# Kernel tuning notes

Hardware: AMD Instinct MI355X
Metric: run time of the kernel (lower is better)

The kernel has to match this reference:

```python
import math
import jax
import jax.numpy as jnp
from jax import lax

D_MODEL = 1024
BATCH = 8
SEQ = 2048
DEPTH = 4

GRID_W = 64
CTX_LEN = 256
N_EVEN = (DEPTH + 1) // 2
N_ODD = DEPTH // 2
N_MOD = 9
DEEPNORM_ALPHA = (2.0 * DEPTH) ** 0.25
DEEPNORM_BETA = (8.0 * DEPTH) ** -0.25
LN_EPS = 1e-5
RMS_EPS = 1e-6
MACARON_WEIGHT = 0.5
FFN_HIDDEN = ((8 * D_MODEL // 3 + 255) // 256) * 256

HYENA_WIDTH = D_MODEL // 2
HYENA_ORDER = 2
HYENA_FILTERS = HYENA_ORDER - 1
HYENA_PROJ = (HYENA_ORDER + 1) * HYENA_WIDTH
HYENA_BANDS = 16
HYENA_EMB = 1 + 2 * HYENA_BANDS
HYENA_FILTER_HIDDEN = 64
HYENA_FAST_DECAY = 0.3
HYENA_SLOW_DECAY = 1.5
HYENA_TARGET = 1e-2

GLA_WIDTH = D_MODEL - HYENA_WIDTH
GLA_HEADS = 4
GLA_DV = GLA_WIDTH // GLA_HEADS
GLA_DK = GLA_DV // 2
GLA_QK = GLA_HEADS * GLA_DK
GLA_RANK = 16
GLA_TAU = 16.0
GLA_CHUNK = 64
EVEN_SIZES = (HYENA_PROJ, GLA_QK, GLA_QK, GLA_WIDTH, GLA_WIDTH, GLA_RANK, GLA_RANK)
EVEN_IN = HYENA_PROJ + 2 * GLA_QK + 2 * GLA_WIDTH + 2 * GLA_RANK

ATTN_HEAD_DIM = 128
ATTN_Q_HEADS = D_MODEL // ATTN_HEAD_DIM
ATTN_KV_HEADS = 2
ATTN_GROUP = ATTN_Q_HEADS // ATTN_KV_HEADS
ATTN_BLOCK = 128
ATTN_Q_WIDTH = ATTN_Q_HEADS * ATTN_HEAD_DIM
ATTN_KV_WIDTH = ATTN_KV_HEADS * ATTN_HEAD_DIM
ODD_IN = ATTN_Q_WIDTH + 2 * ATTN_KV_WIDTH
ROPE_THETA = 10000.0
ROPE_AXIS_PAIRS = ATTN_HEAD_DIM // 4


def layer_norm(x, g, b):
    xf = x.astype(jnp.float32)
    mu = jnp.mean(xf, -1, keepdims=True)
    var = jnp.mean(jnp.square(xf - mu), -1, keepdims=True)
    return ((xf - mu) * lax.rsqrt(var + LN_EPS) * g + b).astype(x.dtype)


def rms_norm(x, g):
    xf = x.astype(jnp.float32)
    return (xf * lax.rsqrt(jnp.mean(xf * xf, -1, keepdims=True) + RMS_EPS) * g).astype(x.dtype)


def mod_input(z, mm, slot):
    return z * (1.0 + mm[:, 3 * slot + 1]) + mm[:, 3 * slot]


def gated_post_norm(z, y, mm, slot, g, b):
    return layer_norm(DEEPNORM_ALPHA * z + mm[:, 3 * slot + 2] * y, g, b)


def swiglu(h, w1, w2):
    gate, up = jnp.split(h @ w1, 2, axis=-1)
    return (jax.nn.silu(gate) * up) @ w2


def ffn_sublayer(z, mm, slot, w1, w2, g, b):
    y = MACARON_WEIGHT * swiglu(mod_input(z, mm, slot), w1, w2)
    return gated_post_norm(z, y, mm, slot, g, b)


def split_sizes(t, sizes):
    idx, acc = [], 0
    for s in sizes[:-1]:
        acc += s
        idx.append(acc)
    return jnp.split(t, idx, axis=-1)


def short_conv3(u, w, b):
    up = jnp.pad(u, ((0, 0), (1, 1), (0, 0)))
    return up[:, :-2] * w[0] + up[:, 1:-1] * w[1] + up[:, 2:] * w[2] + b


def hyena_filter_spectrum(length, w1, b1, fr1, w2, b2, fr2, w3, b3):
    f32 = jnp.float32
    n = jnp.arange(length, dtype=f32)[:, None]
    t = jnp.linspace(0.0, 1.0, length, dtype=f32)[:, None]
    bands = jnp.linspace(1e-4, HYENA_BANDS - 1, HYENA_BANDS, dtype=f32)[None, :]
    ang = 2.0 * math.pi * n * bands / length
    feats = jnp.concatenate([t, jnp.cos(ang), -jnp.sin(ang)], axis=-1)
    h = jnp.sin(fr1.astype(f32) * (feats @ w1.astype(f32) + b1.astype(f32)))
    h = jnp.sin(fr2.astype(f32) * (h @ w2.astype(f32) + b2.astype(f32)))
    h = (h @ w3.astype(f32) + b3.astype(f32)).reshape(length, HYENA_FILTERS, 2, HYENA_WIDTH)
    max_decay = math.log(HYENA_TARGET) / HYENA_FAST_DECAY
    min_decay = math.log(HYENA_TARGET) / HYENA_SLOW_DECAY
    deltas = jnp.abs(jnp.linspace(min_decay, max_decay, HYENA_WIDTH, dtype=f32))
    h = h * jnp.exp(-t[:, :, None, None] * deltas)
    h_fwd, h_bwd = h[:, :, 0], h[:, :, 1]
    k = jnp.concatenate([h_fwd, jnp.zeros_like(h_fwd[:1]), jnp.flip(h_bwd[1:], axis=0)], axis=0)
    k = k * lax.rsqrt(jnp.sum(jnp.square(k), axis=0, keepdims=True) + 1e-6)
    return jnp.fft.rfft(k, axis=0)


def fft_long_conv(z, k_hat, skip):
    L = z.shape[1]
    z_hat = jnp.fft.rfft(z.astype(jnp.float32), n=2 * L, axis=1)
    y = jnp.fft.irfft(z_hat * k_hat, n=2 * L, axis=1)[:, :L]
    return (y + z.astype(jnp.float32) * skip).astype(z.dtype)


def hyena_mix(u, k_hat, conv_w, conv_b, skip):
    parts = jnp.split(short_conv3(u, conv_w, conv_b), HYENA_ORDER + 1, axis=-1)
    z = parts[0]
    for n in range(HYENA_FILTERS):
        z = fft_long_conv(z * parts[n + 1], k_hat[:, n], skip[n])
    return z * parts[HYENA_ORDER]


def gla_chunked(q, k, v, log_a, s0):
    f32 = jnp.float32
    Bn, L, H, _ = q.shape
    n = L // GLA_CHUNK

    def chunks(t):
        return t.reshape(Bn, n, GLA_CHUNK, H, t.shape[-1]).astype(f32)

    qc, kc, vc, gc = chunks(q), chunks(k), chunks(v), chunks(log_a)
    b = jnp.cumsum(gc, axis=2)
    b_last = b[:, :, -1:]
    q_in = qc * jnp.exp(b)
    k_in = kc * jnp.exp(-b)
    k_st = kc * jnp.exp(b_last - b)
    mask = jnp.tril(jnp.ones((GLA_CHUNK, GLA_CHUNK), dtype=bool))
    att = jnp.where(mask, jnp.einsum('bnchd,bnshd->bnhcs', q_in, k_in), 0.0)
    o_intra = jnp.einsum('bnhcs,bnshe->bnche', att, vc)
    ds = jnp.einsum('bnchd,bnche->nbhde', k_st, vc)
    decay = jnp.moveaxis(jnp.exp(b_last[:, :, 0]), 1, 0)

    def step(s, inp):
        dec, d = inp
        return dec[..., None] * s + d, s

    s_final, s_before = lax.scan(step, s0.astype(f32), (decay, ds))
    o_inter = jnp.einsum('bnchd,nbhde->bnche', q_in, s_before)
    o = (o_intra + o_inter).reshape(Bn, L, H, v.shape[-1])
    return o.astype(v.dtype), s_final


def gla_reverse(q, k, v, log_a, s0):
    o, s = gla_chunked(jnp.flip(q, 1), jnp.flip(k, 1), jnp.flip(v, 1), jnp.flip(log_a, 1), s0)
    return jnp.flip(o, 1), s


def even_mixer(a, ac, w_in, w_out, conv_w, conv_b, f_w1, f_b1, f_fr1, f_w2, f_b2, f_fr2, f_w3, f_b3,
               skip, gate_up, gate_b, norm_g, need_ctx):

    def project(z):
        Bn, L = z.shape[:2]
        hy, q, k, v, g, af, ab = split_sizes(z @ w_in, EVEN_SIZES)

        def heads(t, d):
            return t.reshape(Bn, L, GLA_HEADS, d)

        def log_gate(lo, j):
            return heads(jax.nn.log_sigmoid((lo @ gate_up[j] + gate_b[j]).astype(jnp.float32)) / GLA_TAU, GLA_DK)

        return (hy, heads(q, GLA_DK) * GLA_DK ** -0.5, heads(k, GLA_DK), heads(v, GLA_DV), g,
                log_gate(af, 0), log_gate(ab, 1))

    def hyena(hy):
        k_hat = hyena_filter_spectrum(hy.shape[1], f_w1, f_b1, f_fr1, f_w2, f_b2, f_fr2, f_w3, f_b3)
        return hyena_mix(hy, k_hat, conv_w, conv_b, skip)

    def gla_merge(o, g):
        Bn, L = g.shape[:2]
        return rms_norm(o, norm_g).reshape(Bn, L, GLA_WIDTH) * jax.nn.silu(g)

    hy, q, k, v, g, lf, lb = project(a)
    hyc, qc, kc, vc, gc, lfc, lbc = project(ac)
    s0 = jnp.zeros((ac.shape[0], GLA_HEADS, GLA_DK, GLA_DV), jnp.float32)
    oc_f, sc_f = gla_chunked(qc, kc, vc, lfc, s0)
    oc_b, sc_b = gla_reverse(qc, kc, vc, lbc, s0)
    o_f, _ = gla_chunked(q, k, v, lf, sc_f)
    o_b, _ = gla_reverse(q, k, v, lb, sc_b)
    y = jnp.concatenate([hyena(hy), gla_merge(o_f + o_b, g)], axis=-1) @ w_out
    yc = jnp.concatenate([hyena(hyc), gla_merge(oc_f + oc_b, gc)], axis=-1) @ w_out if need_ctx else None
    return y, yc


def rope_axis(x, ang):
    c = jnp.cos(ang)[None, :, None, :]
    s = jnp.sin(ang)[None, :, None, :]
    x1, x2 = jnp.split(x.astype(jnp.float32), 2, axis=-1)
    return jnp.concatenate([x1 * c - x2 * s, x2 * c + x1 * s], axis=-1)


def rope_2d(x, ang_r, ang_c):
    xr, xc = jnp.split(x, 2, axis=-1)
    return jnp.concatenate([rope_axis(xr, ang_r), rope_axis(xc, ang_c)], axis=-1).astype(x.dtype)


def gqa_attend(q, k, v):
    Bn, Lq = q.shape[:2]
    qg = q.reshape(Bn, Lq, ATTN_KV_HEADS, ATTN_GROUP, ATTN_HEAD_DIM)
    s = jnp.einsum('bqkgd,bskd->bkgqs', qg, k, preferred_element_type=jnp.float32) * ATTN_HEAD_DIM ** -0.5
    p = jax.nn.softmax(s, axis=-1).astype(v.dtype)
    o = jnp.einsum('bkgqs,bskd->bqkgd', p, v)
    return o.reshape(Bn, Lq, ATTN_Q_WIDTH)


def odd_mixer(a, ac, w_in, w_out, q_norm, k_norm, ang_r, ang_c, need_ctx):
    def project(z):
        Bn, L = z.shape[:2]
        q, k, v = jnp.split(z @ w_in, [ATTN_Q_WIDTH, ATTN_Q_WIDTH + ATTN_KV_WIDTH], axis=-1)
        q = rms_norm(q.reshape(Bn, L, ATTN_Q_HEADS, ATTN_HEAD_DIM), q_norm)
        k = rms_norm(k.reshape(Bn, L, ATTN_KV_HEADS, ATTN_HEAD_DIM), k_norm)
        return q, k, v.reshape(Bn, L, ATTN_KV_HEADS, ATTN_HEAD_DIM)

    q, k, v = project(a)
    q, k = rope_2d(q, ang_r, ang_c), rope_2d(k, ang_r, ang_c)
    qc, kc, vc = project(ac)
    k_all = jnp.concatenate([k, kc], axis=1)
    v_all = jnp.concatenate([v, vc], axis=1)
    Bn, S = a.shape[:2]
    q_blocks = q.reshape(Bn, S // ATTN_BLOCK, ATTN_BLOCK, ATTN_Q_HEADS, ATTN_HEAD_DIM).swapaxes(0, 1)
    o = lax.map(lambda qb: gqa_attend(qb, k_all, v_all), q_blocks)
    y = o.swapaxes(0, 1).reshape(Bn, S, ATTN_Q_WIDTH) @ w_out
    yc = gqa_attend(qc, kc, vc) @ w_out if need_ctx else None
    return y, yc


def setup_inputs(seed: int = 0) -> dict:
    key = jax.random.key(seed)
    ks = iter(jax.random.split(key, 48))
    f32 = jnp.float32
    D = D_MODEL

    def nrm(shape, scale):
# ... rest of the reference not shown
```

## Files before the change

### kernel.hip

```cpp
#include <hip/hip_runtime.h>
#include <hip/hip_cooperative_groups.h>
#include <cstdio>
#include <cstdint>
#include <cmath>
namespace cg = cooperative_groups;

constexpr int DM = 1024, NBATCH = 8, SEQ = 2048, CTXL = 256;
constexpr int R_LAT = NBATCH * SEQ, R_CTX = NBATCH * CTXL, R_ALL = R_LAT + R_CTX;
constexpr int FH = 2816, EIN = 3104, EINP = 3328, OIN = 1536, NMODC = 9216;
constexpr float ALPHA = 1.681792830507429f;
constexpr float LN_EPS = 1e-5f, RMS_EPS = 1e-6f;
constexpr int NPHASES = 48;

constexpr size_t al256(size_t x) { return (x + 255) / 256 * 256; }
constexpr size_t WS_WT1 = 0;
constexpr size_t WS_WT2 = WS_WT1 + 8ull * 5632 * 1024 * 2;
constexpr size_t WS_WEI = WS_WT2 + 8ull * 1024 * 2816 * 2;
constexpr size_t WS_WEO = WS_WEI + 2ull * EINP * 1024 * 2;
constexpr size_t WS_WAI = WS_WEO + 2ull * 1024 * 1024 * 2;
constexpr size_t WS_WAO = WS_WAI + 2ull * OIN * 1024 * 2;
constexpr size_t WS_MODV = WS_WAO + 2ull * 1024 * 1024 * 2;
constexpr size_t WS_KFL = WS_MODV + al256(4ull * 9 * NMODC * 4);
constexpr size_t WS_KFC = WS_KFL + 2ull * 2 * 512 * 2048 * 4;
constexpr size_t WS_H = WS_KFC + 2ull * 2 * 512 * 256 * 4;
constexpr size_t WS_A = WS_H + (size_t)R_ALL * 1024 * 4;
constexpr size_t WS_U = WS_A + (size_t)R_ALL * 1024 * 2;
constexpr size_t WS_ACT = WS_U;
constexpr size_t WS_PROJ = WS_U;
constexpr size_t WS_MIX = WS_PROJ + (size_t)R_ALL * EINP * 2;
constexpr size_t WS_GLO = WS_MIX + (size_t)R_ALL * 1024 * 2;
constexpr size_t WS_X = WS_GLO + (size_t)R_ALL * 32 * 4;
constexpr size_t WS_P2 = WS_X;
constexpr size_t WS_ZTL = WS_P2 + (size_t)R_ALL * 512 * 2;
constexpr size_t WS_ZTC = WS_ZTL + 512ull * 8 * 2048 * 2;
constexpr size_t WS_DS = WS_ZTC + 512ull * 8 * 256 * 2;
constexpr size_t WS_DEC = WS_DS + 64ull * 36 * 8192 * 4;
constexpr size_t WS_SB = WS_DEC + 64ull * 36 * 64 * 4;
constexpr size_t WS_END_E = WS_SB + 64ull * 36 * 8192 * 2;
constexpr size_t WS_QB = WS_X;
constexpr size_t WS_KB = WS_QB + (size_t)R_ALL * 1024 * 2;
constexpr size_t WS_VB = WS_KB + 8ull * 2 * 2304 * 128 * 2;
constexpr size_t WS_END = WS_END_E;
constexpr int LDS_BYTES = 136 * 1024;

typedef float f32x4 __attribute__((ext_vector_type(4)));
typedef unsigned u32x4 __attribute__((ext_vector_type(4)));
typedef unsigned u32x2 __attribute__((ext_vector_type(2)));

// ... 343 lines not shown
    SBAR(); qkt(pB0, pB1, (bf16*)((char*)K_lds + SHM_K), qr, r32, hi);
    finishSM(pA0, pA1, alA, l_reg, pa0, pa1, pa2, pa3); SBAR();
    SLOAD(SO, (j + SDEPTH) * KVBLK); SBAR();
    pv_d0(o, vb0, pa0, pa1, pa2, pa3); partialSM(pB0, pB1, m_reg, mnB, alB);
    __syncthreads(); SWAIT(); SWRITE(0, SE);
    RESC(alB); __syncthreads();
    SBAR(); qkt(pA0, pA1, K_lds, qr, r32, hi);
    finishSM(pB0, pB1, alB, l_reg, pa0, pa1, pa2, pa3); SBAR();
    if (SDEPTH == 1 || j + 3 < NT) SLOAD(SE, (j + 1 + SDEPTH) * KVBLK); SBAR();
    pv_d0(o, vb0 + (int)SHM_V, pa0, pa1, pa2, pa3); partialSM(pA0, pA1, m_reg, mnA, alA);
    __syncthreads(); SWAIT(); SWRITE(1, SO);
    RESC(alA); __syncthreads();
  }
  SBAR(); qkt(pB0, pB1, (bf16*)((char*)K_lds + SHM_K), qr, r32, hi);
  finishSM(pA0, pA1, alA, l_reg, pa0, pa1, pa2, pa3); SBAR();
  pv_d0(o, vb0, pa0, pa1, pa2, pa3); partialSM(pB0, pB1, m_reg, mnB, alB);
  __syncthreads(); RESC(alB);
  finishSM(pB0, pB1, alB, l_reg, pa0, pa1, pa2, pa3); SBAR();
  pv_d0(o, vb0 + (int)SHM_V, pa0, pa1, pa2, pa3);
  if (hi == 0) li_l[r32] = l_reg; asm volatile("s_waitcnt lgkmcnt(0)" ::: "memory");
  float rli[16];
#pragma unroll
  for (int r = 0; r < 16; ++r) rli[r] = __builtin_amdgcn_rcpf(li_l[crow(r, hi)]);
  bf16* Ow = Ob + (long)(wid * QBLK) * LDO;
#pragma unroll
  for (int r = 0; r < 16; ++r) { int orow = crow(r, hi);
    for (int d0 = 0; d0 < 4; ++d0) Ow[(long)orow * LDO + d0 * 32 + r32] = (bf16)f2bf(o[d0][r] * rli[r]); }
#undef SLOAD
#undef SWRITE
#undef SWAIT
#undef RESC
}
}
typedef unsigned short bf16_t;
typedef short bf16x8 __attribute__((ext_vector_type(8)));
#define MFMA16(a, b, c) __builtin_amdgcn_mfma_f32_16x16x32_bf16((a), (b), (c), 0, 0, 0)

struct Params { const float* in[30]; float* out; unsigned char* ws; int lo, hi; };

__device__ __forceinline__ void phase_mod_filters(const Params& p, unsigned char* smem, int bid, int G, int tid, int wid, int lane) {
    float* sc = (float*)smem;
    float* red = sc + 9 * 1024;
    float* modv = (float*)(p.ws + WS_MODV);
    const float* c = p.in[1]; const float* cctx = p.in[3]; const float* ada_w = p.in[4]; const float* ada_b = p.in[5];
    for (int i = tid; i < 9 * 1024; i += 512) { const int b = i >> 10, k = i & 1023; const float v = b < 8 ? c[b * 1024 + k] : cctx[k]; sc[i] = v / (1.f + __expf(-v)); }
    __syncthreads();
    for (int it = bid; it < 576; it += G) {
        const int l = it / 144, n0 = (it % 144) * 64;
        const float* W = ada_w + (size_t)l * 1024 * NMODC + n0 + lane;
        float acc[9];
#pragma unroll
        for (int b = 0; b < 9; ++b) acc[b] = 0.f;
        const int k0 = wid * 128;
#pragma unroll 8
        for (int k = 0; k < 128; ++k) {
            const float wv = W[(size_t)(k0 + k) * NMODC];
#pragma unroll
            for (int b = 0; b < 9; ++b) acc[b] += sc[b * 1024 + k0 + k] * wv;
        }
#pragma unroll
        for (int b = 0; b < 9; ++b) red[(wid * 9 + b) * 64 + lane] = acc[b];
        __syncthreads();
        for (int i = tid; i < 576; i += 512) {
            const int b = i >> 6, j = i & 63; float s = ada_b[l * NMODC + n0 + j];
#pragma unroll
            for (int w = 0; w < 8; ++w) s += red[(w * 9 + b) * 64 + j];
// ... 55 lines not shown
        *(u32x4*)(WT + (size_t)dn * K + k0 + 8 * c) = o; }
    LDS_WAIT(); asm volatile("" ::: "memory");
}
__device__ __forceinline__ void phase_convert_init(const Params& p, unsigned char* smem, int bid, int G, int tid, int wid, int lane) {
    float* scr = (float*)(smem + wid * 8448);
    const int gw = bid * 8 + wid, NGW = G * 8;
    for (int it = gw; it < 40480; it += NGW) {
        int r = it; const float* W; bf16_t* WT; int K, N, mode = 0;
        if (r < 22528) { const int m = r / 2816; r %= 2816; W = p.in[8] + (size_t)m * 1024 * 5632; WT = (bf16_t*)(p.ws + WS_WT1) + (size_t)m * 5632 * 1024; K = 1024; N = 5632; mode = 1; }
        else if ((r -= 22528) < 11264) { const int m = r / 1408; r %= 1408; W = p.in[9] + (size_t)m * 2816 * 1024; WT = (bf16_t*)(p.ws + WS_WT2) + (size_t)m * 1024 * 2816; K = 2816; N = 1024; }
        else if ((r -= 11264) < 3104) { const int m = r / 1552; r %= 1552; W = p.in[10] + (size_t)m * 1024 * EIN; WT = (bf16_t*)(p.ws + WS_WEI) + (size_t)m * EINP * 1024; K = 1024; N = EIN; }
        else if ((r -= 3104) < 1024) { const int m = r / 512; r %= 512; W = p.in[11] + (size_t)m * 1024 * 1024; WT = (bf16_t*)(p.ws + WS_WEO) + (size_t)m * 1024 * 1024; K = 1024; N = 1024; }
        else if ((r -= 1024) < 1536) { const int m = r / 768; r %= 768; W = p.in[26] + (size_t)m * 1024 * OIN; WT = (bf16_t*)(p.ws + WS_WAI) + (size_t)m * OIN * 1024; K = 1024; N = OIN; }
        else { r -= 1536; const int m = r / 512; r %= 512; W = p.in[27] + (size_t)m * 1024 * 1024; WT = (bf16_t*)(p.ws + WS_WAO) + (size_t)m * 1024 * 1024; K = 1024; N = 1024; }
        transpose_item(W, K, N, WT, mode, scr, r, lane);
    }
    for (int i = bid * 512 + tid; i < 2 * 224 * 128; i += G * 512) { const int m = i / (224 * 128), j = i % (224 * 128);
        *(u32x4*)((bf16_t*)(p.ws + WS_WEI) + (size_t)m * EINP * 1024 + (size_t)EIN * 1024 + (size_t)j * 8) = (u32x4){0u, 0u, 0u, 0u}; }
    const float* modv = (const float*)(p.ws + WS_MODV);
    float* H = (float*)(p.ws + WS_H); bf16_t* A = (bf16_t*)(p.ws + WS_A);
    for (int r = gw; r < R_ALL; r += NGW) {
        const float* src = r < R_LAT ? p.in[0] + (size_t)r * DM : p.in[2] + (size_t)(r - R_LAT) * DM;
        const int b = r < R_LAT ? (r >> 11) : 8;
        const float* sh = modv + (size_t)b * NMODC; const float* scl = sh + 1024;
#pragma unroll
        for (int j = 0; j < 4; ++j) { const int col = 4 * lane + 256 * j;
            const f32x4 v = *(const f32x4*)(src + col); const f32x4 s = *(const f32x4*)(sh + col), q = *(const f32x4*)(scl + col);
            *(f32x4*)(H + (size_t)r * DM + col) = v;
            const f32x4 a = v * (1.f + q) + s;
            u32x2 w; w.x = pk2(a[0], a[1]); w.y = pk2(a[2], a[3]); *(u32x2*)(A + (size_t)r * DM + col) = w; }
    }
}

__device__ __forceinline__ void phase_ln(const Params& p, int sl, int nrows, int bid, int G, int wid, int lane) {
    const int gw = bid * 8 + wid, NGW = G * 8;
    const float* g = p.in[6] + (size_t)sl * DM; const float* bt = p.in[7] + (size_t)sl * DM;
    const bool last = sl == 11;
    const int sn = sl + 1, ln_ = sn / 3, slotn = sn % 3;
    const float* modn = (const float*)(p.ws + WS_MODV) + (size_t)(last ? 0 : ln_) * 9 * NMODC + (size_t)(3 * (last ? 0 : slotn)) * 1024;
    float* H = (float*)(p.ws + WS_H); bf16_t* A = (bf16_t*)(p.ws + WS_A);
    for (int r = gw; r < nrows; r += NGW) {
        float* hr = H + (size_t)r * DM; f32x4 v[4]; float s = 0.f;
#pragma unroll
        for (int j = 0; j < 4; ++j) { v[j] = *(const f32x4*)(hr + 4 * lane + 256 * j); s += (v[j][0] + v[j][1]) + (v[j][2] + v[j][3]); }
        const float mean = wave_sum(s) * (1.f / DM); float s2 = 0.f;
#pragma unroll
        for (int j = 0; j < 4; ++j) { v[j] = v[j] - mean; s2 += (v[j][0] * v[j][0] + v[j][1] * v[j][1]) + (v[j][2] * v[j][2] + v[j][3] * v[j][3]); }
        const float rstd = rsqrtf(wave_sum(s2) * (1.f / DM) + LN_EPS);
        const int b = r < R_LAT ? (r >> 11) : 8;
        const float* sh = modn + (size_t)b * NMODC; const float* scl = sh + 1024;
#pragma unroll
        for (int j = 0; j < 4; ++j) { const int col = 4 * lane + 256 * j;
            const f32x4 hv = v[j] * rstd * *(const f32x4*)(g + col) + *(const f32x4*)(bt + col);
            if (last) { *(f32x4*)(p.out + (size_t)r * DM + col) = hv; }
            else { *(f32x4*)(hr + col) = hv;
                const f32x4 a = hv * (1.f + *(const f32x4*)(scl + col)) + *(const f32x4*)(sh + col);
                u32x2 w; w.x = pk2(a[0], a[1]); w.y = pk2(a[2], a[3]); *(u32x2*)(A + (size_t)r * DM + col) = w; }
        }
    }
}

__device__ __forceinline__ void phase_normrope(const Params& p, int o, int bid, int G, int wid, int lane) {
    const int gw = bid * 8 + wid, NGW = G * 8;
    const bf16_t* PROJ = (const bf16_t*)(p.ws + WS_PROJ); bf16_t* QB = (bf16_t*)(p.ws + WS_QB); bf16_t* KB = (bf16_t*)(p.ws + WS_KB); bf16_t* VB = (bf16_t*)(p.ws + WS_VB);
    const float* qn = p.in[28] + o * 128; const float* kn = p.in[29] + o * 128;
    const int half = lane >> 5, pp = lane & 31;
    const float invf = powf(10000.f, -(float)pp / 32.f);
    const int i1 = half * 64 + pp, i2 = i1 + 32;
    const float gq1 = qn[i1], gq2 = qn[i2], gk1 = kn[i1], gk2 = kn[i2];
    for (int r = gw; r < R_ALL; r += NGW) {
        const bf16_t* pr = PROJ + (size_t)r * OIN;
        const bool lat = r < R_LAT; const int b = lat ? (r >> 11) : ((r - R_LAT) >> 8); const int t = lat ? (r & 2047) : ((r - R_LAT) & 255);
        float cs = 1.f, sn = 0.f;
        if (lat) { const float pos = (float)(half ? (t & 63) : (t >> 6)); const float ang = pos * invf; cs = cosf(ang); sn = sinf(ang); }
        const int kpos = lat ? t : 2048 + t;
#pragma unroll
        for (int hh = 0; hh < 10; ++hh) {
            const int base = hh < 8 ? hh * 128 : 1024 + (hh - 8) * 128;
            float x1 = bf2f(pr[base + i1]), x2 = bf2f(pr[base + i2]);
            const float ss = wave_sum(x1 * x1 + x2 * x2);
            const float rstd = rsqrtf(ss * (1.f / 128.f) + RMS_EPS);
            x1 *= rstd * (hh < 8 ? gq1 : gk1); x2 *= rstd * (hh < 8 ? gq2 : gk2);
            const float y1 = x1 * cs - x2 * sn, y2 = x2 * cs + x1 * sn;
            bf16_t* dst = hh < 8 ? QB + (size_t)r * 1024 + hh * 128 : KB + ((size_t)(b * 2 + (hh - 8)) * 2304 + kpos) * 128;
            dst[i1] = (bf16_t)f2bf(y1); dst[i2] = (bf16_t)f2bf(y2);
        }
#pragma unroll
// ... 39 lines not shown
        for (int k = 0; k < 10; ++k) { const int t = t0 + tr * 8 + k - 1; const bool ok = t >= 0 && t < L;
#pragma unroll
            for (int pt = 0; pt < 3; ++pt) uu[pt][k] = ok ? bf2f(pr[(size_t)t * EINP + pt * 512 + c]) : 0.f; }
#pragma unroll
        for (int i = 0; i < 8; ++i) { float pv[3];
#pragma unroll
            for (int pt = 0; pt < 3; ++pt) pv[pt] = uu[pt][i] * w[pt][0] + uu[pt][i + 1] * w[pt][1] + uu[pt][i + 2] * w[pt][2] + bb[pt];
            zl[cl * 72 + tr * 8 + i] = (bf16_t)f2bf(pv[0] * pv[1]);
            P2[(size_t)(rowbase + t0 + tr * 8 + i) * 512 + c] = (bf16_t)f2bf(pv[2]); }
        __syncthreads();
        { const int cc = tid >> 3, part = tid & 7;
          *(u32x4*)(ZT + ((size_t)(ct * 64 + cc) * 8 + b) * L + t0 + part * 8) = *(const u32x4*)(zl + cc * 72 + part * 8); }
        __syncthreads();
    }
}
__device__ __forceinline__ void phase_hyena_fin(const Params& p, unsigned char* smem, int bid, int G, int tid) {
    const bf16_t* P2 = (const bf16_t*)(p.ws + WS_P2); bf16_t* MIX = (bf16_t*)(p.ws + WS_MIX);
    bf16_t* zl = (bf16_t*)smem;
    for (int u = bid; u < 2304; u += G) {
        int set, b, t0, ct, L, rowbase; hy_decode(u, set, b, t0, ct, L, rowbase);
        const bf16_t* ZT = set ? (const bf16_t*)(p.ws + WS_ZTC) : (const bf16_t*)(p.ws + WS_ZTL);
        { const int cc = tid >> 3, part = tid & 7;
          *(u32x4*)(zl + cc * 72 + part * 8) = *(const u32x4*)(ZT + ((size_t)(ct * 64 + cc) * 8 + b) * L + t0 + part * 8); }
        __syncthreads();
        const int cl = tid & 63, tr = tid >> 6, c = ct * 64 + cl;
#pragma unroll
        for (int i = 0; i < 8; ++i) { const int t = t0 + tr * 8 + i;
            const float y = bf2f(zl[cl * 72 + tr * 8 + i]), p2 = bf2f(P2[(size_t)(rowbase + t) * 512 + c]);
            MIX[(size_t)(rowbase + t) * 1024 + c] = (bf16_t)f2bf(y * p2); }
        __syncthreads();
    }
}

__device__ __forceinline__ void toeplitz_unit(unsigned char* smem, const float* kf_f, const float* kf_b, bf16_t* zt, float skip, int L, int tid, int wid, int lane) {
    const int CP = 2 * L + 8;
    bf16_t* Gc = (bf16_t*)smem;
    bf16_t* zs = (bf16_t*)(smem + (size_t)8 * CP * 2);
    float* red = (float*)(smem + (size_t)8 * CP * 2 + (size_t)8 * L * 2);
    float ss = 0.f;
    for (int i = tid; i < L; i += 512) { const float a = kf_f[i]; ss += a * a; if (i >= 1) { const float b = kf_b[i]; ss += b * b; } }
    ss = wave_sum(ss); if (lane == 0) red[wid] = ss;
    for (int i = tid; i < L; i += 512) ((u32x4*)zs)[i] = ((const u32x4*)zt)[i];
    __syncthreads();
    float tot = 0.f;
#pragma unroll
    for (int w = 0; w < 8; ++w) tot += red[w];
    const float nrm = rsqrtf(tot + 1e-6f);
    for (int pidx = tid; pidx < CP; pidx += 512) {
#pragma unroll
        for (int m = 0; m < 8; ++m) { const int x = pidx - m; float v = 0.f;
            if (x >= 1 && x <= L) v = kf_f[L - x]; else if (x > L && x <= 2 * L - 1) v = kf_b[x - L];
            Gc[m * CP + pidx] = (bf16_t)f2bf(v * nrm); }
    }
    __syncthreads();
    const int row = lane & 15, kg = lane >> 4;
    const int nJ = L / 32, tbw = (L / 16) / 8;
    const bf16_t* Gm = Gc + (row & 7) * CP;
    const bf16_t* zb = zs + (row & 7) * L + kg * 8;
    for (int g = 0; g < tbw; g += 2) {
        const int I0 = wid * tbw + g;
        f32x4 acc0 = {0.f, 0.f, 0.f, 0.f}, acc1 = {0.f, 0.f, 0.f, 0.f};
        const bf16_t* pa0 = Gm + (L - 16 * I0 + kg * 8 - (row & 8)); const bf16_t* pa1 = pa0 - 16;
        for (int J = 0; J < nJ; ++J) {
            const bf16x8 bz = *(const bf16x8*)(zb + 32 * J);
            const bf16x8 a0 = *(const bf16x8*)(pa0 + 32 * J);
            const bf16x8 a1 = *(const bf16x8*)(pa1 + 32 * J);
            acc0 = MFMA16(a0, bz, acc0); acc1 = MFMA16(a1, bz, acc1);
        }
        if (row < 8) {
#pragma unroll
            for (int q = 0; q < 2; ++q) { const f32x4 a = q ? acc1 : acc0; const int t = 16 * (I0 + q) + kg * 4;
                const bf16_t* zz = zs + row * L + t;
                u32x2 w; w.x = pk2(a[0] + bf2f(zz[0]) * skip, a[1] + bf2f(zz[1]) * skip); w.y = pk2(a[2] + bf2f(zz[2]) * skip, a[3] + bf2f(zz[3]) * skip);
                *(u32x2*)(zt + (size_t)row * L + t) = w; }
        }
    }
    __syncthreads();
}

constexpr int GL_LO = 0, GL_TOT = 8192, GL_BLAST = 10240, GL_QI = 10752, GL_KI = GL_QI + 18432, GL_KT = GL_KI + 18432, GL_VT = GL_KT + 18432, GL_ATT = GL_VT + 18432, GL_SSQ = GL_ATT + 18432;
template <bool DS>
__device__ __forceinline__ void gla_stage(unsigned char* smem, const bf16_t* PROJ, const float* GLO, const float* gate_up, const float* gate_b, int rowbase, int h, int tid) {
    float* lo_s = (float*)(smem + GL_LO); float* tot = (float*)(smem + GL_TOT); float* blast = (float*)(smem + GL_BLAST);
    bf16_t* qi = (bf16_t*)(smem + GL_QI); bf16_t* ki = (bf16_t*)(smem + GL_KI); bf16_t* kT = (bf16_t*)(smem + GL_KT); bf16_t* vT = (bf16_t*)(smem + GL_VT);
    ((f32x4*)lo_s)[tid] = ((const f32x4*)(GLO + (size_t)rowbase * 32))[tid];
    { const int dv = tid & 127, tg = tid >> 7;
#pragma unroll 4
      for (int i = 0; i < 16; ++i) { const int tok = tg * 16 + i; vT[dv * 72 + tok] = PROJ[(size_t)(rowbase + tok) * EINP + 2048 + h * 128 + dv]; } }
    __syncthreads();
    const int d = tid & 63, dir = (tid >> 6) & 1, qtr = tid >> 7;
    float gu[16];
#pragma unroll
    for (int r = 0; r < 16; ++r) gu[r] = gate_up[(dir * 16 + r) * 256 + h * 64 + d];
    const float gb = gate_b[dir * 256 + h * 64 + d];
    float lg[16];
#pragma unroll
    for (int i = 0; i < 16; ++i) { const int tok = qtr * 16 + i; float x = gb;
#pragma unroll
        for (int r = 0; r < 16; ++r) x += lo_s[tok * 32 + dir * 16 + r] * gu[r];
        lg[i] = (fminf(x, 0.f) - log1pf(__expf(-fabsf(x)))) * (1.f / 16.f); }
    float total;
    if (dir == 0) {
#pragma unroll
        for (int i = 1; i < 16; ++i) lg[i] += lg[i - 1];
        total = lg[15];
    } else {
#pragma unroll
// ... 105 lines not shown
#pragma unroll
            for (int rb = 0; rb < 4; ++rb) { f32x4 acc = {0.f, 0.f, 0.f, 0.f};
#pragma unroll
                for (int dir = 0; dir < 2; ++dir)
#pragma unroll
                    for (int ks = 0; ks < 2; ++ks) {
                        const bf16x8 a1 = *(const bf16x8*)(att + (dir * 64 + rb * 16 + row) * 72 + ks * 32 + kg * 8); acc = MFMA16(a1, bv[ks], acc);
                        const bf16x8 a2 = *(const bf16x8*)(qi + (dir * 64 + rb * 16 + row) * 72 + ks * 32 + kg * 8); acc = MFMA16(a2, bs[dir][ks], acc); }
                o[rb] = acc; }
#pragma unroll
            for (int rb = 0; rb < 4; ++rb)
#pragma unroll
                for (int i = 0; i < 4; ++i) { float s = o[rb][i] * o[rb][i];
                    s += __shfl_xor(s, 1); s += __shfl_xor(s, 2); s += __shfl_xor(s, 4); s += __shfl_xor(s, 8);
                    if (row == 0) ssq[wid * 64 + rb * 16 + kg * 4 + i] = s; }
            __syncthreads();
            const int dv = dvb * 16 + row; const float gn = ng[dv];
#pragma unroll
            for (int rb = 0; rb < 4; ++rb)
#pragma unroll
                for (int i = 0; i < 4; ++i) { const int tok = rb * 16 + kg * 4 + i; float t = 0.f;
#pragma unroll
                    for (int w = 0; w < 8; ++w) t += ssq[w * 64 + tok];
                    const float rstd = rsqrtf(t * (1.f / 128.f) + RMS_EPS);
                    const float gval = bf2f(PROJ[(size_t)(rowbase + tok) * EINP + 2560 + h * 128 + dv]);
                    MIX[(size_t)(rowbase + tok) * 1024 + 512 + h * 128 + dv] = (bf16_t)f2bf(o[rb][i] * rstd * gn * silu_f(gval)); }
        }
        __syncthreads();
    }
}
#ifndef MK_MULTI
#define MK_MULTI 0
#endif
__global__ void __launch_bounds__(512) mega_fwd(Params p) {
    extern __shared__ __attribute__((aligned(16))) unsigned char smem[];
    cg::grid_group grid = cg::this_grid();
    const int bid = blockIdx.x, G = gridDim.x;
    PG8_LAS unsigned char* lds3 = (PG8_LAS unsigned char*)smem;
    int ph = 0;
#define PH_BEGIN if (ph >= p.lo && ph < p.hi) { const int tid = otid(); const int wid = __builtin_amdgcn_readfirstlane(tid >> 6), lane = tid & 63; unsigned char* ws = p.ws; asm volatile("" : "+s"(ws)); (void)wid; (void)lane; (void)ws;
#define PH_END   if (ph + 1 < p.hi) grid.sync(); } ++ph;

    PH_BEGIN
#ifndef SKIP_MISC
 phase_mod_filters(p, smem, bid, G, tid, wid, lane);
#endif
 PH_END
    PH_BEGIN
#ifndef SKIP_MISC
 phase_convert_init(p, smem, bid, G, tid, wid, lane);
#endif
 PH_END

    for (int sl = 0; sl < 12; ++sl) {
        const int l = sl / 3, kind = sl % 3;
        const bool lastl = (l == 3), even = ((l & 1) == 0);
        const int eo = l >> 1;
        const int Mtail = (lastl && kind >= 1) ? R_LAT : R_ALL;
        if (kind != 1) {
            const int s = kind == 0 ? 0 : 1;
            PH_BEGIN
                pg8::Gemm g{(const pg8::bf16_t*)(ws + WS_A), (const pg8::bf16_t*)(ws + WS_WT1) + (size_t)(l * 2 + s) * 5632 * 1024, Mtail, 5632, 1024};
                pg8::StaticOrder S; S.init(g.M, g.N, G, bid);
                pg8::EpiSwiglu E{(pg8::bf16_t*)(ws + WS_ACT)};

#ifndef SKIP_G1
                pg8::gemm_phase<pg8::EpiSwiglu, pg8::StaticOrder, true, true>(lds3, g, S, E);
#endif

            PH_END
        } else {
            PH_BEGIN
                pg8::Gemm g{(const pg8::bf16_t*)(ws + WS_A), even ? (const pg8::bf16_t*)(ws + WS_WEI) + (size_t)eo * EINP * 1024 : (const pg8::bf16_t*)(ws + WS_WAI) + (size_t)eo * OIN * 1024,
                            R_ALL, even ? EINP : OIN, 1024};
                pg8::StaticOrder S; S.init(g.M, g.N, G, bid);
                pg8::EpiProj E{(pg8::bf16_t*)(ws + WS_PROJ), even ? EINP : OIN, even ? 3072 : (1 << 30), (float*)(ws + WS_GLO)};

#ifndef SKIP_PROJ
                pg8::gemm_phase<pg8::EpiProj, pg8::StaticOrder, true, true>(lds3, g, S, E);
#endif

            PH_END
            if (even) {
                PH_BEGIN
#ifndef SKIP_EVEN
 phase_shortconv(p, eo, smem, bid, G, tid); phase_gla_ds(p, eo, smem, bid, G, tid, wid, lane);
#endif
 PH_END
                PH_BEGIN
#ifndef SKIP_EVEN
                    phase_gla_scan(p, bid, G, tid);
                    for (int u = bid; u < 1024; u += G) {
                        const int set = u >= 512, c = u & 511, L = set ? 256 : 2048;
                        const float* kf = (set ? (const float*)(ws + WS_KFC) : (const float*)(ws + WS_KFL)) + (size_t)eo * 2 * 512 * L;
                        bf16_t* zt = (set ? (bf16_t*)(ws + WS_ZTC) : (bf16_t*)(ws + WS_ZTL)) + (size_t)c * 8 * L;
                        toeplitz_unit(smem, kf + (size_t)c * L, kf + (size_t)(512 + c) * L, zt, p.in[22][eo * 512 + c], L, tid, wid, lane);
                    }
#endif
                PH_END
                PH_BEGIN
#ifndef SKIP_EVEN
 phase_gla_out(p, eo, smem, bid, G, tid, wid, lane); phase_hyena_fin(p, smem, bid, G, tid);
#endif
 PH_END
            } else {
                PH_BEGIN
#ifndef SKIP_MISC
 phase_normrope(p, eo, bid, G, wid, lane);
#endif
 PH_END
                PH_BEGIN
#ifndef SKIP_ATTN
 phase_attn(p, !lastl, smem, bid, G);
#endif
 PH_END
            }
        }
        PH_BEGIN
            const pg8::bf16_t* Aop; const pg8::bf16_t* Bop; int K; float scale;
            if (kind != 1) { const int s = kind == 0 ? 0 : 1; Aop = (const pg8::bf16_t*)(ws + WS_ACT); Bop = (const pg8::bf16_t*)(ws + WS_WT2) + (size_t)(l * 2 + s) * 1024 * 2816; K = 2816; scale = 0.5f; }
            else { Aop = (const pg8::bf16_t*)(ws + WS_MIX); Bop = (even ? (const pg8::bf16_t*)(ws + WS_WEO) : (const pg8::bf16_t*)(ws + WS_WAO)) + (size_t)eo * 1024 * 1024; K = 1024; scale = 1.f; }
            pg8::Gemm g{Aop, Bop, Mtail, 1024, K};
            pg8::StaticOrder S; S.init(g.M, g.N, G, bid);
            pg8::EpiResid E{(float*)(ws + WS_H), (const float*)(ws + WS_MODV) + (size_t)l * 9 * NMODC + (size_t)(3 * kind + 2) * 1024, scale};

#ifndef SKIP_RESID
            pg8::gemm_phase<pg8::EpiResid, pg8::StaticOrder, true, true>(lds3, g, S, E);
#endif

        PH_END
        PH_BEGIN
#ifndef SKIP_MISC
 phase_ln(p, sl, Mtail, bid, G, wid, lane);
#endif
 PH_END
    }
#undef PH_BEGIN
#undef PH_END
}

extern "C" void kernel_launch(void* const* d_in, const int* in_sizes, int n_in, void* d_out, int out_size, void* d_ws, size_t ws_size, hipStream_t stream) {
    static int grid = 0;
    if (grid == 0) {
        if (n_in != 30 || out_size != R_LAT * DM || ws_size < WS_END) { fprintf(stderr, "kernel_launch: unexpected shapes: n_in %d out %d ws %zu (need %zu)\n", n_in, out_size, ws_size, (size_t)WS_END); grid = -1; return; }
        int dev = 0, cus = 0, per_cu = 0;
        hipGetDevice(&dev); hipDeviceGetAttribute(&cus, hipDeviceAttributeMultiprocessorCount, dev);
        if (hipFuncSetAttribute((const void*)mega_fwd, hipFuncAttributeMaxDynamicSharedMemorySize, LDS_BYTES) != hipSuccess) { fprintf(stderr, "kernel_launch: hipFuncSetAttribute failed\n"); grid = -1; return; }
        if (hipOccupancyMaxActiveBlocksPerMultiprocessor(&per_cu, (const void*)mega_fwd, 512, LDS_BYTES) != hipSuccess || per_cu < 1) { fprintf(stderr, "kernel_launch: occupancy query gives %d\n", per_cu); per_cu = 1; }
        (void)hipGetLastError();
        grid = cus * 1;
        if (grid <= 0) grid = 256;
    }
    if (grid < 0) return;
    Params p{};
    for (int i = 0; i < 30; ++i) p.in[i] = (const float*)d_in[i];
    p.out = (float*)d_out; p.ws = (unsigned char*)d_ws;
#if MK_MULTI
    for (int ph = 0; ph < NPHASES; ++ph) { p.lo = ph; p.hi = ph + 1; hipLaunchKernelGGL(mega_fwd, dim3(grid), dim3(512), LDS_BYTES, stream, p); }
#else
    p.lo = 0; p.hi = NPHASES;
    void* args[] = {&p};
    hipError_t e = hipLaunchCooperativeKernel((const void*)mega_fwd, dim3(grid), dim3(512), args, LDS_BYTES, stream);
    if (e != hipSuccess) fprintf(stderr, "kernel_launch: cooperative launch failed: %s (grid %d)\n", hipGetErrorString(e), grid);
#endif
}
```

Before: 7.129 ms.

## Replace cooperative grid sync with a two-level XCD-aware hierarchical barrier

```diff
diff --git a/kernel.hip b/kernel.hip
--- a/kernel.hip
+++ b/kernel.hip
@@ -13,7 +13,8 @@
 constexpr int NPHASES = 48;
 
 constexpr size_t al256(size_t x) { return (x + 255) / 256 * 256; }
-constexpr size_t WS_WT1 = 0;
+constexpr size_t WS_CTL = 0;
+constexpr size_t WS_WT1 = 16384;
 constexpr size_t WS_WT2 = WS_WT1 + 8ull * 5632 * 1024 * 2;
 constexpr size_t WS_WEI = WS_WT2 + 8ull * 1024 * 2816 * 2;
 constexpr size_t WS_WEO = WS_WEI + 2ull * EINP * 1024 * 2;
@@ -423,6 +424,74 @@
 #undef RESC
 }
 }
+#define LAS __attribute__((address_space(3)))
+#define XB_TMO      128
+#define XB_XCNT(j)  (256  + 64 * (j))
+#define XB_XSUB(j)  (1280 + 64 * (j))
+#define XB_XGEN(j)  (2304 + 64 * (j))
+#define XB_TOP      3328
+#define XB_TOPGEN   3392
+#define XCD_BAR_WORDS 3456
+#define XB_SPIN_CAP (1u << 18)
+
+__device__ __forceinline__ unsigned xb_ld(unsigned* p)              { return __hip_atomic_load(p, __ATOMIC_RELAXED, __HIP_MEMORY_SCOPE_AGENT); }
+__device__ __forceinline__ unsigned xb_add(unsigned* p, unsigned v) { return __hip_atomic_fetch_add(p, v, __ATOMIC_RELAXED, __HIP_MEMORY_SCOPE_AGENT); }
+__device__ __forceinline__ unsigned xb_xcc_id() { return (unsigned)__builtin_amdgcn_s_getreg((3 << 11) | 20) & 0xFu; }
+#define XB_SPIN(cond, bar) do { unsigned _sp = 0; while (cond) { __builtin_amdgcn_s_sleep(1); \
+    if ((++_sp & 255u) == 0u) { if (xb_ld(&(bar)[XB_TMO])) break; if (_sp > XB_SPIN_CAP) { atomicAdd(&(bar)[XB_TMO], 1u); break; } } } } while (0)
+
+struct XcdBarrier {
+    unsigned* bar; unsigned x;
+    volatile LAS unsigned* st;
+};
+
+__device__ __forceinline__ XcdBarrier xcd_barrier_post(unsigned* bar, volatile LAS unsigned* st) {
+    XcdBarrier b; b.bar = bar; b.x = xb_xcc_id(); b.st = st;
+    if (threadIdx.x == 0) (void)xb_add(&bar[XB_XCNT(b.x)], 1u);
+    return b;
+}
+__device__ __forceinline__ void xcd_barrier_complete(unsigned* bar, unsigned x, unsigned& nloc, unsigned& nx) {
+    const unsigned G = gridDim.x * gridDim.y * gridDim.z;
+    unsigned sum, cnt, mine, sp = 0u;
+    for (;;) {
+        sum = 0u; cnt = 0u; mine = 0u;
+#pragma unroll
+        for (unsigned j = 0; j < 16; ++j) { const unsigned c = xb_ld(&bar[XB_XCNT(j)]); sum += c; cnt += (c > 0u) ? 1u : 0u; mine = (j == x) ? c : mine; }
+        if (sum == G) break;
+        __builtin_amdgcn_s_sleep(1);
+        if ((++sp & 255u) == 0u) { if (xb_ld(&bar[XB_TMO])) break; if (sp > XB_SPIN_CAP) { atomicAdd(&bar[XB_TMO], 1u); break; } }
+    }
+    nloc = mine > 0u ? mine : 1u; nx = cnt > 0u ? cnt : 1u;
+}
+
+__device__ __forceinline__ void xcd_barrier(const XcdBarrier& b) {
+    asm volatile("s_waitcnt vmcnt(0)" ::: "memory");
+    __syncthreads();
+    if (threadIdx.x == 0) {
+        unsigned* bar = b.bar;
+        __builtin_amdgcn_s_waitcnt(0);
+        unsigned nloc = b.st[0], nx = b.st[1];
+        if (nloc == 0u) { xcd_barrier_complete(bar, b.x, nloc, nx); b.st[0] = nloc; b.st[1] = nx; }
+        const unsigned old = xb_add(&bar[XB_XSUB(b.x)], 1u);
+        const unsigned gen = old / nloc;
+        if (old + 1u == (gen + 1u) * nloc) {
+            __builtin_amdgcn_fence(__ATOMIC_RELEASE, "agent");
+            asm volatile("s_waitcnt vmcnt(0)" ::: "memory");
+            const unsigned og = xb_add(&bar[XB_TOP], 1u);
+            const unsigned tg = og / nx;
+            if (og + 1u == (tg + 1u) * nx) xb_add(&bar[XB_TOPGEN], 1u);
+            else XB_SPIN(xb_ld(&bar[XB_TOPGEN]) == tg, bar);
+            __builtin_amdgcn_fence(__ATOMIC_ACQUIRE, "agent");
+            xb_add(&bar[XB_XGEN(b.x)], 1u);
+            asm volatile("s_waitcnt vmcnt(0)" ::: "memory");
+        } else {
+            XB_SPIN(xb_ld(&bar[XB_XGEN(b.x)]) == gen, bar);
+            __builtin_amdgcn_fence(__ATOMIC_ACQUIRE, "agent");
+            asm volatile("s_waitcnt vmcnt(0)" ::: "memory");
+        }
+    }
+    __syncthreads();
+}
 typedef unsigned short bf16_t;
 typedef short bf16x8 __attribute__((ext_vector_type(8)));
 #define MFMA16(a, b, c) __builtin_amdgcn_mfma_f32_16x16x32_bf16((a), (b), (c), 0, 0, 0)
@@ -544,13 +613,12 @@
     }
 }
 
-__device__ __forceinline__ void phase_ln(const Params& p, int sl, int nrows, int bid, int G, int wid, int lane) {
+__device__ __forceinline__ void phase_ln(const Params& p, float* H, bf16_t* A, float* outp, int sl, int nrows, int bid, int G, int wid, int lane) {
     const int gw = bid * 8 + wid, NGW = G * 8;
     const float* g = p.in[6] + (size_t)sl * DM; const float* bt = p.in[7] + (size_t)sl * DM;
     const bool last = sl == 11;
     const int sn = sl + 1, ln_ = sn / 3, slotn = sn % 3;
     const float* modn = (const float*)(p.ws + WS_MODV) + (size_t)(last ? 0 : ln_) * 9 * NMODC + (size_t)(3 * (last ? 0 : slotn)) * 1024;
-    float* H = (float*)(p.ws + WS_H); bf16_t* A = (bf16_t*)(p.ws + WS_A);
     for (int r = gw; r < nrows; r += NGW) {
         float* hr = H + (size_t)r * DM; f32x4 v[4]; float s = 0.f;
 #pragma unroll
@@ -564,7 +632,7 @@
 #pragma unroll
         for (int j = 0; j < 4; ++j) { const int col = 4 * lane + 256 * j;
             const f32x4 hv = v[j] * rstd * *(const f32x4*)(g + col) + *(const f32x4*)(bt + col);
-            if (last) { *(f32x4*)(p.out + (size_t)r * DM + col) = hv; }
+            if (last) { *(f32x4*)(outp + (size_t)r * DM + col) = hv; }
             else { *(f32x4*)(hr + col) = hv;
                 const f32x4 a = hv * (1.f + *(const f32x4*)(scl + col)) + *(const f32x4*)(sh + col);
                 u32x2 w; w.x = pk2(a[0], a[1]); w.y = pk2(a[2], a[3]); *(u32x2*)(A + (size_t)r * DM + col) = w; }
@@ -670,7 +738,7 @@
     }
 }
 
-__device__ __forceinline__ void toeplitz_unit(unsigned char* smem, const float* kf_f, const float* kf_b, bf16_t* zt, float skip, int L, int tid, int wid, int lane) {
+__device__ __forceinline__ void toeplitz_unit(unsigned char* smem, const float* kf_f, const float* kf_b, const bf16_t* zt, bf16_t* yt, float skip, int L, int tid, int wid, int lane) {
     const int CP = 2 * L + 8;
     bf16_t* Gc = (bf16_t*)smem;
     bf16_t* zs = (bf16_t*)(smem + (size_t)8 * CP * 2);
@@ -710,7 +778,7 @@
             for (int q = 0; q < 2; ++q) { const f32x4 a = q ? acc1 : acc0; const int t = 16 * (I0 + q) + kg * 4;
                 const bf16_t* zz = zs + row * L + t;
                 u32x2 w; w.x = pk2(a[0] + bf2f(zz[0]) * skip, a[1] + bf2f(zz[1]) * skip); w.y = pk2(a[2] + bf2f(zz[2]) * skip, a[3] + bf2f(zz[3]) * skip);
-                *(u32x2*)(zt + (size_t)row * L + t) = w; }
+                *(u32x2*)(yt + (size_t)row * L + t) = w; }
         }
     }
     __syncthreads();
@@ -882,25 +950,50 @@
 #ifndef MK_MULTI
 #define MK_MULTI 0
 #endif
+#ifndef REP_G1
+#define REP_G1 1
+#endif
+#ifndef REP_PROJ
+#define REP_PROJ 1
+#endif
+#ifndef REP_RESID
+#define REP_RESID 1
+#endif
+#ifndef REP_LN
+#define REP_LN 1
+#endif
+#ifndef REP_ATTN
+#define REP_ATTN 1
+#endif
+#ifndef REP_E2
+#define REP_E2 1
+#endif
+#ifndef REP_E3
+#define REP_E3 1
+#endif
+#ifndef REP_E4
+#define REP_E4 1
+#endif
+#ifndef REP_P01
+#define REP_P01 1
+#endif
+constexpr size_t WS_SCR_H = WS_END;
+constexpr size_t WS_SCR_A = WS_SCR_H + (size_t)R_ALL * 1024 * 4;
 __global__ void __launch_bounds__(512) mega_fwd(Params p) {
     extern __shared__ __attribute__((aligned(16))) unsigned char smem[];
     cg::grid_group grid = cg::this_grid();
     const int bid = blockIdx.x, G = gridDim.x;
     PG8_LAS unsigned char* lds3 = (PG8_LAS unsigned char*)smem;
+    volatile LAS unsigned* bst = (volatile LAS unsigned*)(lds3 + LDS_BYTES - 16);
+    if (threadIdx.x < 4) bst[threadIdx.x] = 0u;
+    __syncthreads();
+    XcdBarrier bar = xcd_barrier_post((unsigned*)(p.ws + WS_CTL), bst);
     int ph = 0;
 #define PH_BEGIN if (ph >= p.lo && ph < p.hi) { const int tid = otid(); const int wid = __builtin_amdgcn_readfirstlane(tid >> 6), lane = tid & 63; unsigned char* ws = p.ws; asm volatile("" : "+s"(ws)); (void)wid; (void)lane; (void)ws;
-#define PH_END   if (ph + 1 < p.hi) grid.sync(); } ++ph;
-
-    PH_BEGIN
-#ifndef SKIP_MISC
- phase_mod_filters(p, smem, bid, G, tid, wid, lane);
-#endif
- PH_END
-    PH_BEGIN
-#ifndef SKIP_MISC
- phase_convert_init(p, smem, bid, G, tid, wid, lane);
-#endif
- PH_END
+#define PH_END   if (ph + 1 < p.hi) { if (ph == p.lo) grid.sync(); else xcd_barrier(bar); } } ++ph;
+
+    PH_BEGIN for (int rep = 0; rep < REP_P01; ++rep) { phase_mod_filters(p, smem, bid, G, tid, wid, lane); __syncthreads(); } PH_END
+    PH_BEGIN for (int rep = 0; rep < REP_P01; ++rep) { phase_convert_init(p, smem, bid, G, tid, wid, lane); __syncthreads(); } PH_END
 
     for (int sl = 0; sl < 12; ++sl) {
         const int l = sl / 3, kind = sl % 3;
@@ -913,11 +1006,8 @@
                 pg8::Gemm g{(const pg8::bf16_t*)(ws + WS_A), (const pg8::bf16_t*)(ws + WS_WT1) + (size_t)(l * 2 + s) * 5632 * 1024, Mtail, 5632, 1024};
                 pg8::StaticOrder S; S.init(g.M, g.N, G, bid);
                 pg8::EpiSwiglu E{(pg8::bf16_t*)(ws + WS_ACT)};
-
-#ifndef SKIP_G1
-                pg8::gemm_phase<pg8::EpiSwiglu, pg8::StaticOrder, true, true>(lds3, g, S, E);
-#endif
-
+                for (int rep = 0; rep < REP_G1; ++rep)
+                    pg8::gemm_phase<pg8::EpiSwiglu, pg8::StaticOrder, true, true>(lds3, g, S, E);
             PH_END
         } else {
             PH_BEGIN
@@ -925,45 +1015,27 @@
                             R_ALL, even ? EINP : OIN, 1024};
                 pg8::StaticOrder S; S.init(g.M, g.N, G, bid);
                 pg8::EpiProj E{(pg8::bf16_t*)(ws + WS_PROJ), even ? EINP : OIN, even ? 3072 : (1 << 30), (float*)(ws + WS_GLO)};
-
-#ifndef SKIP_PROJ
-                pg8::gemm_phase<pg8::EpiProj, pg8::StaticOrder, true, true>(lds3, g, S, E);
-#endif
-
+                for (int rep = 0; rep < REP_PROJ; ++rep)
+                    pg8::gemm_phase<pg8::EpiProj, pg8::StaticOrder, true, true>(lds3, g, S, E);
             PH_END
             if (even) {
+                PH_BEGIN for (int rep = 0; rep < REP_E2; ++rep) { phase_shortconv(p, eo, smem, bid, G, tid); phase_gla_ds(p, eo, smem, bid, G, tid, wid, lane); } PH_END
                 PH_BEGIN
-#ifndef SKIP_EVEN
- phase_shortconv(p, eo, smem, bid, G, tid); phase_gla_ds(p, eo, smem, bid, G, tid, wid, lane);
-#endif
- PH_END
-                PH_BEGIN
-#ifndef SKIP_EVEN
-                    phase_gla_scan(p, bid, G, tid);
-                    for (int u = bid; u < 1024; u += G) {
-                        const int set = u >= 512, c = u & 511, L = set ? 256 : 2048;
-                        const float* kf = (set ? (const float*)(ws + WS_KFC) : (const float*)(ws + WS_KFL)) + (size_t)eo * 2 * 512 * L;
-                        bf16_t* zt = (set ? (bf16_t*)(ws + WS_ZTC) : (bf16_t*)(ws + WS_ZTL)) + (size_t)c * 8 * L;
-                        toeplitz_unit(smem, kf + (size_t)c * L, kf + (size_t)(512 + c) * L, zt, p.in[22][eo * 512 + c], L, tid, wid, lane);
+                    for (int rep = 0; rep < REP_E3; ++rep) {
+                        phase_gla_scan(p, bid, G, tid);
+                        for (int u = bid; u < 1024; u += G) {
+                            const int set = u >= 512, c = u & 511, L = set ? 256 : 2048;
+                            const float* kf = (set ? (const float*)(ws + WS_KFC) : (const float*)(ws + WS_KFL)) + (size_t)eo * 2 * 512 * L;
+                            bf16_t* zt = (set ? (bf16_t*)(ws + WS_ZTC) : (bf16_t*)(ws + WS_ZTL)) + (size_t)c * 8 * L;
+                            bf16_t* yt = rep + 1 < REP_E3 ? (bf16_t*)(ws + WS_SCR_H) + (size_t)u * 8 * 2048 : zt;
+                            toeplitz_unit(smem, kf + (size_t)c * L, kf + (size_t)(512 + c) * L, zt, yt, p.in[22][eo * 512 + c], L, tid, wid, lane);
+                        }
                     }
-#endif
                 PH_END
-                PH_BEGIN
-#ifndef SKIP_EVEN
- phase_gla_out(p, eo, smem, bid, G, tid, wid, lane); phase_hyena_fin(p, smem, bid, G, tid);
-#endif
- PH_END
+                PH_BEGIN for (int rep = 0; rep < REP_E4; ++rep) { phase_gla_out(p, eo, smem, bid, G, tid, wid, lane); phase_hyena_fin(p, smem, bid, G, tid); } PH_END
             } else {
-                PH_BEGIN
-#ifndef SKIP_MISC
- phase_normrope(p, eo, bid, G, wid, lane);
-#endif
- PH_END
-                PH_BEGIN
-#ifndef SKIP_ATTN
- phase_attn(p, !lastl, smem, bid, G);
-#endif
- PH_END
+                PH_BEGIN for (int rep = 0; rep < REP_ATTN; ++rep) phase_normrope(p, eo, bid, G, wid, lane); PH_END
+                PH_BEGIN for (int rep = 0; rep < REP_ATTN; ++rep) phase_attn(p, !lastl, smem, bid, G); PH_END
             }
         }
         PH_BEGIN
@@ -972,18 +1044,17 @@
             else { Aop = (const pg8::bf16_t*)(ws + WS_MIX); Bop = (even ? (const pg8::bf16_t*)(ws + WS_WEO) : (const pg8::bf16_t*)(ws + WS_WAO)) + (size_t)eo * 1024 * 1024; K = 1024; scale = 1.f; }
             pg8::Gemm g{Aop, Bop, Mtail, 1024, K};
             pg8::StaticOrder S; S.init(g.M, g.N, G, bid);
-            pg8::EpiResid E{(float*)(ws + WS_H), (const float*)(ws + WS_MODV) + (size_t)l * 9 * NMODC + (size_t)(3 * kind + 2) * 1024, scale};
-
-#ifndef SKIP_RESID
-            pg8::gemm_phase<pg8::EpiResid, pg8::StaticOrder, true, true>(lds3, g, S, E);
-#endif
-
+            for (int rep = 0; rep < REP_RESID; ++rep) {
+                pg8::EpiResid E{(float*)(ws + (rep + 1 < REP_RESID ? WS_SCR_H : WS_H)), (const float*)(ws + WS_MODV) + (size_t)l * 9 * NMODC + (size_t)(3 * kind + 2) * 1024, scale};
+                pg8::gemm_phase<pg8::EpiResid, pg8::StaticOrder, true, true>(lds3, g, S, E);
+            }
         PH_END
         PH_BEGIN
-#ifndef SKIP_MISC
- phase_ln(p, sl, Mtail, bid, G, wid, lane);
-#endif
- PH_END
+            for (int rep = 0; rep < REP_LN; ++rep) {
+                const bool scr = rep + 1 < REP_LN;
+                phase_ln(p, (float*)(ws + (scr ? WS_SCR_H : WS_H)), (bf16_t*)(ws + (scr ? WS_SCR_A : WS_A)), scr ? (float*)(ws + WS_SCR_H) : p.out, sl, Mtail, bid, G, wid, lane);
+            }
+        PH_END
     }
 #undef PH_BEGIN
 #undef PH_END
@@ -992,9 +1063,9 @@
 extern "C" void kernel_launch(void* const* d_in, const int* in_sizes, int n_in, void* d_out, int out_size, void* d_ws, size_t ws_size, hipStream_t stream) {
     static int grid = 0;
     if (grid == 0) {
-        if (n_in != 30 || out_size != R_LAT * DM || ws_size < WS_END) { fprintf(stderr, "kernel_launch: unexpected shapes: n_in %d out %d ws %zu (need %zu)\n", n_in, out_size, ws_size, (size_t)WS_END); grid = -1; return; }
+        if (n_in != 30 || out_size != R_LAT * DM || ws_size < WS_SCR_A + (size_t)R_ALL * 1024 * 2) { fprintf(stderr, "kernel_launch: unexpected shapes: n_in %d out %d ws %zu (need %zu)\n", n_in, out_size, ws_size, (size_t)WS_END); grid = -1; return; }
         int dev = 0, cus = 0, per_cu = 0;
-        hipGetDevice(&dev); hipDeviceGetAttribute(&cus, hipDeviceAttributeMultiprocessorCount, dev);
+        (void)hipGetDevice(&dev); (void)hipDeviceGetAttribute(&cus, hipDeviceAttributeMultiprocessorCount, dev);
         if (hipFuncSetAttribute((const void*)mega_fwd, hipFuncAttributeMaxDynamicSharedMemorySize, LDS_BYTES) != hipSuccess) { fprintf(stderr, "kernel_launch: hipFuncSetAttribute failed\n"); grid = -1; return; }
         if (hipOccupancyMaxActiveBlocksPerMultiprocessor(&per_cu, (const void*)mega_fwd, 512, LDS_BYTES) != hipSuccess || per_cu < 1) { fprintf(stderr, "kernel_launch: occupancy query gives %d\n", per_cu); per_cu = 1; }
         (void)hipGetLastError();
@@ -1009,6 +1080,7 @@
     for (int ph = 0; ph < NPHASES; ++ph) { p.lo = ph; p.hi = ph + 1; hipLaunchKernelGGL(mega_fwd, dim3(grid), dim3(512), LDS_BYTES, stream, p); }
 #else
     p.lo = 0; p.hi = NPHASES;
+    if (hipMemsetAsync((char*)d_ws + WS_CTL, 0, 16384, stream) != hipSuccess) { fprintf(stderr, "kernel_launch: memset failed\n"); return; }
     void* args[] = {&p};
     hipError_t e = hipLaunchCooperativeKernel((const void*)mega_fwd, dim3(grid), dim3(512), args, LDS_BYTES, stream);
     if (e != hipSuccess) fprintf(stderr, "kernel_launch: cooperative launch failed: %s (grid %d)\n", hipGetErrorString(e), grid);
```

New measurement: 6.243 ms. 12.4% less time.
